# Kernel optimization log

Hardware: AMD Instinct MI355X
Metric: run time of the kernel (lower is better)

## Reference

```python
import jax, jax.numpy as jnp
from jax import lax

D_MODEL = 1024
BATCH = 8
SEQ = 2048
DEPTH = 4
DEC_BATCH = 128
DEC_SEQ = 1
PAST_LEN = 8192

HEAD_DIM = 64
N_HEADS = 8
N_KV = 2
GQA_G = N_HEADS // N_KV
WINDOW = 128
BLK = WINDOW
ROPE_THETA = 10000.0
R_HEADS = 4
R_DK = 128
R_DV = 128
HGRN_CHUNK = 64
ATTN_W = N_HEADS * HEAD_DIM
KV_W = N_KV * HEAD_DIM
R_KW = R_HEADS * R_DK
R_VW = R_HEADS * R_DV
MIX_W = ATTN_W + R_VW
P_IN = ATTN_W + 2 * KV_W + 2 * R_KW + 2 * R_VW
N_MEM = 256
X_HEADS = 4
X_HEAD_DIM = D_MODEL // X_HEADS
D_FF = 2816
CONV_W = 3
EPS = 1e-6


def rms_norm(x, g):
    x32 = x.astype(jnp.float32)
    y = x32 * lax.rsqrt(jnp.mean(x32 * x32, axis=-1, keepdims=True) + EPS)
    return (y * g.astype(jnp.float32)).astype(x.dtype)


def rope(x, pos):
    half = HEAD_DIM // 2
    inv_freq = ROPE_THETA ** (-jnp.arange(half, dtype=jnp.float32) / half)
    ang = pos.astype(jnp.float32)[:, None] * inv_freq[None, :]
    cos = jnp.cos(ang)[None, :, None, :]
    sin = jnp.sin(ang)[None, :, None, :]
    x32 = x.astype(jnp.float32)
    x1, x2 = x32[..., :half], x32[..., half:]
    return jnp.concatenate([x1 * cos - x2 * sin, x2 * cos + x1 * sin], axis=-1).astype(x.dtype)


def sink_attention(q, k, v, mask, sink):
    s = jnp.einsum('...qkgd,...skd->...kgqs', q.astype(jnp.float32), k.astype(jnp.float32)) * (HEAD_DIM ** -0.5)
    s = jnp.where(mask, s, -jnp.inf)
    sk = sink.astype(jnp.float32)[..., None, None]
    m = jnp.maximum(jnp.max(s, axis=-1, keepdims=True), sk)
    p = jnp.exp(s - m)
    p = p / (jnp.sum(p, axis=-1, keepdims=True) + jnp.exp(sk - m))
    return jnp.einsum('...kgqs,...skd->...qkgd', p, v.astype(jnp.float32))


def swa_prompt(q, k, v, sink):
    B, L = q.shape[0], q.shape[1]
    nb = L // BLK
    qb = q.reshape(B, nb, BLK, N_KV, GQA_G, HEAD_DIM)
    pad = ((0, 0), (BLK, 0), (0, 0), (0, 0))
    kp = jnp.pad(k, pad).reshape(B, nb + 1, BLK, N_KV, HEAD_DIM)
    vp = jnp.pad(v, pad).reshape(B, nb + 1, BLK, N_KV, HEAD_DIM)
    kb = jnp.concatenate([kp[:, :-1], kp[:, 1:]], axis=2)
    vb = jnp.concatenate([vp[:, :-1], vp[:, 1:]], axis=2)
    qpos = jnp.arange(nb)[:, None] * BLK + jnp.arange(BLK)[None, :]
    kpos = jnp.arange(nb)[:, None] * BLK - BLK + jnp.arange(2 * BLK)[None, :]
    diff = qpos[:, :, None] - kpos[:, None, :]
    mask = (diff >= 0) & (diff <= WINDOW) & (kpos[:, None, :] >= 0)
    mask = mask[None, :, None, None]
    o = sink_attention(qb, kb, vb, mask, sink.reshape(N_KV, GQA_G))
    return o.reshape(B, L, ATTN_W)


def swa_sample(q, k, v, buf_k, buf_v, pos, sink):
    DB, L = q.shape[0], q.shape[1]
    W = buf_k.shape[1]
    kk = jnp.concatenate([buf_k.astype(k.dtype), k], axis=1)
    vv = jnp.concatenate([buf_v.astype(v.dtype), v], axis=1)
    kpos = jnp.concatenate([pos[0] - W + jnp.arange(W, dtype=jnp.int32), pos])
    diff = pos[:, None] - kpos[None, :]
    mask = (diff >= 0) & (diff <= WINDOW)
    o = sink_attention(q.reshape(DB, L, N_KV, GQA_G, HEAD_DIM), kk, vv, mask, sink.reshape(N_KV, GQA_G))
    return o.reshape(DB, L, ATTN_W)


def hgrn_chunked(q, g, k, v, s0, chunk):
    B, L = q.shape[0], q.shape[1]
    n = L // chunk

    def to_chunks(t):
        return jnp.moveaxis(t.reshape(B, n, chunk, t.shape[2], t.shape[3]), 1, 0)

    tril = jnp.tril(jnp.ones((chunk, chunk), dtype=bool))[None, :, :, None, None]

    def step(S, inp):
        qc, gc, kc, vc = inp
        b = jnp.cumsum(gc, axis=1)
        dec = jnp.exp(jnp.where(tril, b[:, :, None] - b[:, None, :], -jnp.inf))
        att = jnp.einsum('btshk,bshk->bhts', qc[:, :, None] * dec, kc)
        o = jnp.einsum('bhts,bshv->bthv', att, vc) + jnp.einsum('bthk,bhkv->bthv', qc * jnp.exp(b), S)
        b_last = b[:, -1]
        S = jnp.exp(b_last)[..., None] * S + jnp.einsum('bshk,bshv->bhkv', kc * jnp.exp(b_last[:, None] - b), vc)
        return S, o

    S, o = lax.scan(step, s0, (to_chunks(q), to_chunks(g), to_chunks(k), to_chunks(v)))
    o = jnp.moveaxis(o, 0, 1).reshape(B, L, R_HEADS, R_DV)
    return o, S


def hgrn_branch(qr, fr, ir, gr, lb_l, gn_l, s0, chunk):
    B, L = qr.shape[0], qr.shape[1]
    lb = lb_l.reshape(R_HEADS, R_DK)
    z = fr.astype(jnp.float32).reshape(B, L, R_HEADS, R_DK)
    logf = jnp.logaddexp(jnp.log(lb), jnp.log1p(-lb) + jax.nn.log_sigmoid(z))
    k = (1.0 - lb) * jax.nn.sigmoid(-z)
    q = jax.nn.silu(qr.astype(jnp.float32)).reshape(B, L, R_HEADS, R_DK)
    v = ir.astype(jnp.float32).reshape(B, L, R_HEADS, R_DV)
    o, S = hgrn_chunked(q, logf, k, v, s0, chunk)
    o = o * lax.rsqrt(jnp.mean(o * o, axis=-1, keepdims=True) + EPS) * gn_l.astype(jnp.float32).reshape(R_HEADS, R_DV)
    o = o.reshape(B, L, R_VW) * jax.nn.silu(gr.astype(jnp.float32))
    return o, S


def token_mixer(h, pos, w_in_l, w_o_l, sink_l, lb_l, gn_l, s0, chunk, buf_k, buf_v):
    B, L = h.shape[0], h.shape[1]
    proj = h @ w_in_l
    offs = [ATTN_W, ATTN_W + KV_W, ATTN_W + 2 * KV_W, ATTN_W + 2 * KV_W + R_KW,
            ATTN_W + 2 * KV_W + 2 * R_KW, ATTN_W + 2 * KV_W + 2 * R_KW + R_VW]
    qa, ka, va, qr, fr, ir, gr = jnp.split(proj, offs, axis=-1)
    qa = rope(qa.reshape(B, L, N_HEADS, HEAD_DIM), pos)
    ka = rope(ka.reshape(B, L, N_KV, HEAD_DIM), pos)
    va = va.reshape(B, L, N_KV, HEAD_DIM)
    if buf_k is None:
        attn = swa_prompt(qa, ka, va, sink_l)
    else:
        attn = swa_sample(qa, ka, va, buf_k, buf_v, pos, sink_l)
    rec, S = hgrn_branch(qr, fr, ir, gr, lb_l, gn_l, s0, chunk)
    mixed = jnp.concatenate([attn, rec], axis=-1).astype(h.dtype) @ w_o_l
    return mixed, ka, va, S


def cross_attention(h, mk, mv, w_xq_l, w_xo_l):
    B, L = h.shape[0], h.shape[1]
    q = (h @ w_xq_l).reshape(B, L, X_HEADS, X_HEAD_DIM)
    s = jnp.einsum('bqhd,bmhd->bhqm', q.astype(jnp.float32), mk.astype(jnp.float32)) * (X_HEAD_DIM ** -0.5)
    p = jax.nn.softmax(s, axis=-1)
    o = jnp.einsum('bhqm,bmhd->bqhd', p, mv.astype(jnp.float32))
    return o.reshape(B, L, D_MODEL).astype(h.dtype) @ w_xo_l


def conv_ffn(h, w_up_l, conv_w_l, conv_b_l, w_down_l, buf):
    u = h @ w_up_l
    L = u.shape[1]
    up = jnp.concatenate([buf.astype(u.dtype), u], axis=1)
    c = conv_b_l
    for j in range(CONV_W):
        c = c + up[:, j:j + L] * conv_w_l[j]
    a, b = jnp.split(c, 2, axis=-1)
    y = (jax.nn.silu(a) * b) @ w_down_l
    return y, up[:, -(CONV_W - 1):]


def setup_inputs(seed: int = 0) -> dict:
    key = jax.random.key(seed)
    ks = jax.random.split(key, 32)
    nrm = jax.random.normal
    f32 = jnp.float32
    w_buf = min(WINDOW, PAST_LEN)

    def gain(k, shape):
        return 1.0 + 0.05 * nrm(k, shape, f32)

    return {
        'x_prompt': nrm(ks[0], (BATCH, SEQ, D_MODEL), f32),
        'x_sample': nrm(ks[1], (DEC_BATCH, DEC_SEQ, D_MODEL), f32),
        'cache_win_k': nrm(ks[2], (DEPTH, DEC_BATCH, w_buf, N_KV, HEAD_DIM), f32),
        'cache_win_v': nrm(ks[3], (DEPTH, DEC_BATCH, w_buf, N_KV, HEAD_DIM), f32),
        'cache_mem_k': nrm(ks[4], (DEPTH, DEC_BATCH, N_MEM, X_HEADS, X_HEAD_DIM), f32),
        'cache_mem_v': nrm(ks[5], (DEPTH, DEC_BATCH, N_MEM, X_HEADS, X_HEAD_DIM), f32),
        'state_hgrn': 0.3 * nrm(ks[6], (DEPTH, DEC_BATCH, R_HEADS, R_DK, R_DV), f32),
        'cache_ffn_conv': nrm(ks[7], (DEPTH, DEC_BATCH, CONV_W - 1, 2 * D_FF), f32),
        'mem_prompt': nrm(ks[8], (BATCH, N_MEM, D_MODEL), f32),
        'w_in': nrm(ks[9], (DEPTH, D_MODEL, P_IN), f32) * D_MODEL ** -0.5,
        'w_o': nrm(ks[10], (DEPTH, MIX_W, D_MODEL), f32) * MIX_W ** -0.5,
        'attn_sinks': 0.5 * nrm(ks[11], (DEPTH, N_HEADS), f32),
        'lb_logits': 0.5 * nrm(ks[12], (DEPTH, R_KW), f32),
        'hgrn_norm': gain(ks[13], (DEPTH, R_VW)),
        'w_xq': nrm(ks[14], (DEPTH, D_MODEL, D_MODEL), f32) * D_MODEL ** -0.5,
        'w_xk': nrm(ks[15], (DEPTH, D_MODEL, D_MODEL), f32) * D_MODEL ** -0.5,
        'w_xv': nrm(ks[16], (DEPTH, D_MODEL, D_MODEL), f32) * D_MODEL ** -0.5,
        'w_xo': nrm(ks[17], (DEPTH, D_MODEL, D_MODEL), f32) * D_MODEL ** -0.5,
        'w_up': nrm(ks[18], (DEPTH, D_MODEL, 2 * D_FF), f32) * D_MODEL ** -0.5,
        'conv_w': nrm(ks[19], (DEPTH, CONV_W, 2 * D_FF), f32) * CONV_W ** -0.5,
        'conv_b': 0.02 * nrm(ks[20], (DEPTH, 2 * D_FF), f32),
        'w_down': nrm(ks[21], (DEPTH, D_FF, D_MODEL), f32) * D_FF ** -0.5,
        'g_pre_mix': gain(ks[22], (DEPTH, D_MODEL)),
        'g_post_mix': gain(ks[23], (DEPTH, D_MODEL)),
        'g_pre_x': gain(ks[24], (DEPTH, D_MODEL)),
        'g_post_x': gain(ks[25], (DEPTH, D_MODEL)),
        'g_mem': gain(ks[26], (DEPTH, D_MODEL)),
        'g_pre_ffn': gain(ks[27], (DEPTH, D_MODEL)),
        'g_post_ffn': gain(ks[28], (DEPTH, D_MODEL)),
    }


def reference(x_prompt, x_sample, cache_win_k, cache_win_v, cache_mem_k, cache_mem_v, state_hgrn, cache_ffn_conv,
              mem_prompt, w_in, w_o, attn_sinks, lb_logits, hgrn_norm, w_xq, w_xk, w_xv, w_xo, w_up, conv_w, conv_b,
              w_down, g_pre_mix, g_post_mix, g_pre_x, g_post_x, g_mem, g_pre_ffn, g_post_ffn):
    c = jnp.cumsum(jax.nn.softmax(lb_logits.astype(jnp.float32), axis=0), axis=0)
    lb = c - c[0:1]

    xp, xs = x_prompt, x_sample
    Bp, Lp = xp.shape[0], xp.shape[1]
    Ls = xs.shape[1]
    pos_p = jnp.arange(Lp, dtype=jnp.int32)
    pos_s = PAST_LEN + jnp.arange(Ls, dtype=jnp.int32)
    n_keep = min(WINDOW, Lp)
    chunk_p = min(HGRN_CHUNK, Lp)

    wkp, wvp, wks, wvs, mkp, mvp, hsp, hss, cvp, cvs = [], [], [], [], [], [], [], [], [], []
    for l in range(DEPTH):
        mp, kp_, vp_, Sp = token_mixer(rms_norm(xp, g_pre_mix[l]), pos_p, w_in[l], w_o[l], attn_sinks[l], lb[l],
                                       hgrn_norm[l], jnp.zeros((Bp, R_HEADS, R_DK, R_DV), jnp.float32), chunk_p,
                                       None, None)
        xp = xp + rms_norm(mp, g_post_mix[l])
        ms, ks_, vs_, Ss = token_mixer(rms_norm(xs, g_pre_mix[l]), pos_s, w_in[l], w_o[l], attn_sinks[l], lb[l],
                                       hgrn_norm[l], state_hgrn[l].astype(jnp.float32), Ls,
                                       cache_win_k[l], cache_win_v[l])
        xs = xs + rms_norm(ms, g_post_mix[l])
        wkp.append(kp_[:, -n_keep:])
        wvp.append(vp_[:, -n_keep:])
        wks.append(ks_)
# ... rest of the reference not shown
```

## Files before the change

kernel.hip:

```cpp
#include <hip/hip_runtime.h>
#include <cstdio>
#include <cstdint>
#include <cmath>
namespace pg8 {
#define PG8_LAS __attribute__((address_space(3)))
typedef unsigned short bf16_t;
typedef short bf16x8 __attribute__((ext_vector_type(8)));
typedef float f32x4 __attribute__((ext_vector_type(4)));
typedef unsigned u32x4 __attribute__((ext_vector_type(4)));
constexpr int BM = 256, BK = 64, HALF = 128, HTB = HALF * BK * 2  , STAGE_BYTES = 8 * HTB, NXCD = 8, WGM = 8;

__host__ __device__ __forceinline__ int lds_byte(int r, int c) { const int st = (r >> 4) * 2 + (c >> 5), rr = r & 15, cc = c & 31, ob = rr * 64 + cc * 2; return st * 1024 + (ob ^ (((ob >> 9) & 1) << 5)); }
__host__ __device__ __forceinline__ void stage_rc(int b, int& R, int& C) { const int st = b / 1024, sb = b % 1024, swz = sb ^ (((sb >> 9) & 1) << 5); R = (st >> 1) * 16 + swz / 64; C = (st & 1) * 32 + (swz % 64) / 2; }
__host__ __device__ __forceinline__ int perm32(int rho) { const int n = rho >> 4, i = rho & 15; return 8 * (i >> 2) + 4 * n + (i & 3); }

struct Unit { int pm, pn; };
struct Gemm { const bf16_t* A; const bf16_t* Bt; int M, N, K; };

struct StaticOrder {
    int nM, nN, nwg, G, c;
    __host__ __device__ void init(int M, int N, int G_, int c_) { nM = M / BM; nN = N / BM; nwg = nM * nN; G = G_; c = c_; }
    __host__ __device__ bool next(int i, Unit& u) const {
        const long L = (long)i * G + c; if (L >= nwg) return false;
        int wgid = (int)L; { const int q = nwg / NXCD, r = nwg % NXCD, xcd = wgid % NXCD, off = wgid / NXCD; wgid = (xcd < r ? xcd * (q + 1) : r * (q + 1) + (xcd - r) * q) + off; }
// ... 359 lines not shown
                            tp[0] = (bf16_t)(w0 & 0xffffu); tp[256] = (bf16_t)(w0 >> 16); tp[512] = (bf16_t)(w1 & 0xffffu); tp[768] = (bf16_t)(w1 >> 16); } }
        }
    }
};
struct BlockDiagOrder {
    int G, c;
    __device__ __forceinline__ bool next(int i, Unit& u) const { const int L = i * G + c; if (L >= 256) return false; const int layer = L >> 6, r = L & 63; u.pm = layer * 8 + (r & 7); u.pn = layer * 8 + (r >> 3); return true; }
    __device__ __forceinline__ void a_ready(const Unit&) const {}
    __device__ __forceinline__ void done(const Unit&) const {}
};
}
#define XB_TMO      128
#define XB_XCNT(j)  (256  + 64 * (j))
#define XB_XSUB(j)  (1280 + 64 * (j))
#define XB_XGEN(j)  (2304 + 64 * (j))
#define XB_TOP      3328
#define XB_TOPGEN   3392
#define XCD_BAR_WORDS 3456
#define XB_SPIN_CAP (1u << 18)

__device__ __forceinline__ unsigned xb_ld(unsigned* p)              { return __hip_atomic_load(p, __ATOMIC_RELAXED, __HIP_MEMORY_SCOPE_AGENT); }
__device__ __forceinline__ unsigned xb_add(unsigned* p, unsigned v) { return __hip_atomic_fetch_add(p, v, __ATOMIC_RELAXED, __HIP_MEMORY_SCOPE_AGENT); }
__device__ __forceinline__ unsigned xb_xcc_id() { return (unsigned)__builtin_amdgcn_s_getreg((3 << 11) | 20) & 0xFu; }
#define XB_SPIN(cond, bar) do { unsigned _sp = 0; while (cond) { __builtin_amdgcn_s_sleep(1); \
    if ((++_sp & 255u) == 0u) { if (xb_ld(&(bar)[XB_TMO])) break; if (_sp > XB_SPIN_CAP) { atomicAdd(&(bar)[XB_TMO], 1u); break; } } } } while (0)

struct XcdBarrier {
    unsigned* bar; unsigned x;
    volatile LAS unsigned* st;
};

__device__ __forceinline__ XcdBarrier xcd_barrier_post(unsigned* bar, volatile LAS unsigned* st) {
    XcdBarrier b; b.bar = bar; b.x = xb_xcc_id(); b.st = st;
    if (threadIdx.x == 0) (void)xb_add(&bar[XB_XCNT(b.x)], 1u);
    return b;
}
__device__ __forceinline__ void xcd_barrier_complete(unsigned* bar, unsigned x, unsigned& nloc, unsigned& nx) {
    const unsigned G = gridDim.x * gridDim.y * gridDim.z;
    unsigned sum, cnt, mine, sp = 0u;
    for (;;) {
        sum = 0u; cnt = 0u; mine = 0u;
#pragma unroll
        for (unsigned j = 0; j < 16; ++j) { const unsigned c = xb_ld(&bar[XB_XCNT(j)]); sum += c; cnt += (c > 0u) ? 1u : 0u; mine = (j == x) ? c : mine; }
        if (sum == G) break;
        __builtin_amdgcn_s_sleep(1);
        if ((++sp & 255u) == 0u) { if (xb_ld(&bar[XB_TMO])) break; if (sp > XB_SPIN_CAP) { atomicAdd(&bar[XB_TMO], 1u); break; } }
    }
    nloc = mine > 0u ? mine : 1u; nx = cnt > 0u ? cnt : 1u;
}

__device__ __forceinline__ void xcd_barrier(const XcdBarrier& b) {
    asm volatile("s_waitcnt vmcnt(0)" ::: "memory");
    __syncthreads();
    if (threadIdx.x == 0) {
        unsigned* bar = b.bar;
        __builtin_amdgcn_s_waitcnt(0);
        unsigned nloc = b.st[0], nx = b.st[1];
        if (nloc == 0u) { xcd_barrier_complete(bar, b.x, nloc, nx); b.st[0] = nloc; b.st[1] = nx; }
        const unsigned old = xb_add(&bar[XB_XSUB(b.x)], 1u);
        const unsigned gen = old / nloc;
        if (old + 1u == (gen + 1u) * nloc) {
            __builtin_amdgcn_fence(__ATOMIC_RELEASE, "agent");
            asm volatile("s_waitcnt vmcnt(0)" ::: "memory");
            const unsigned og = xb_add(&bar[XB_TOP], 1u);
            const unsigned tg = og / nx;
            if (og + 1u == (tg + 1u) * nx) xb_add(&bar[XB_TOPGEN], 1u);
            else XB_SPIN(xb_ld(&bar[XB_TOPGEN]) == tg, bar);
            __builtin_amdgcn_fence(__ATOMIC_ACQUIRE, "agent");
            xb_add(&bar[XB_XGEN(b.x)], 1u);
            asm volatile("s_waitcnt vmcnt(0)" ::: "memory");
        } else {
            XB_SPIN(xb_ld(&bar[XB_XGEN(b.x)]) == gen, bar);
            __builtin_amdgcn_fence(__ATOMIC_ACQUIRE, "agent");
            asm volatile("s_waitcnt vmcnt(0)" ::: "memory");
        }
    }
    __syncthreads();
}

struct Frame {
    LAS unsigned char* lds;
    volatile LAS unsigned* MISC;
    unsigned* ctl;
    int tid, lane, wave, G, gw, ngw;
    const float* const* in; float* out; unsigned char* ws;
};
#define IN_XP 0
#define IN_XS 1
#define IN_CWK 2
#define IN_CWV 3
#define IN_CMK 4
#define IN_CMV 5
#define IN_SH 6
#define IN_CFC 7
#define IN_MEM 8
#define IN_WIN 9
#define IN_WO 10
#define IN_SINK 11
#define IN_LBL 12
#define IN_HN 13
#define IN_WXQ 14
#define IN_WXK 15
#define IN_WXV 16
#define IN_WXO 17
#define IN_WUP 18
#define IN_CW 19
#define IN_CB 20
#define IN_WDN 21
#define IN_GPM 22
#define IN_GQM 23
#define IN_GPX 24
#define IN_GQX 25
#define IN_GMEM 26
#define IN_GPF 27
#define IN_GQF 28

__device__ __forceinline__ void p0_transpose_item(const float* W, int K, int N, bf16* WT, int row_off, LAS float* scr, int item, int lane, const float* gk = nullptr, bf16* WTT = nullptr) {
    const int nblk = N / 32, kb = item / nblk, nb = item % nblk, k0 = 64 * kb, n0 = 32 * nb;
#pragma unroll 8
    for (int i = 0; i < 32; ++i) { const int kk = 2 * i + (lane >> 5); scr[kk * 33 + (lane & 31)] = W[(size_t)(k0 + kk) * N + n0 + (lane & 31)]; }
    LDS_WAIT(); asm volatile("" ::: "memory");
    const int c = lane & 7;
    float g8[8];
    if (gk) { const f32x4 a_ = *(const f32x4*)(gk + k0 + 8 * c), b_ = *(const f32x4*)(gk + k0 + 8 * c + 4); g8[0] = a_.x; g8[1] = a_.y; g8[2] = a_.z; g8[3] = a_.w; g8[4] = b_.x; g8[5] = b_.y; g8[6] = b_.z; g8[7] = b_.w; } else {
#pragma unroll
        for (int e = 0; e < 8; ++e) g8[e] = 1.f; }
#pragma unroll
    for (int j = 0; j < 4; ++j) { const int n = (lane >> 3) + 8 * j; const LAS float* s = scr + (8 * c) * 33 + n;
        v4u o; o.x = cvtpk(s[0 * 33] * g8[0], s[1 * 33] * g8[1]); o.y = cvtpk(s[2 * 33] * g8[2], s[3 * 33] * g8[3]); o.z = cvtpk(s[4 * 33] * g8[4], s[5 * 33] * g8[5]); o.w = cvtpk(s[6 * 33] * g8[6], s[7 * 33] * g8[7]);
        *(GAS v4u*)(WT + (size_t)(row_off + n0 + n) * K + k0 + 8 * c) = o;
        if (WTT) { const int nn = n0 + n, kk_ = k0 + 8 * c; *(GAS v4u*)(WTT + ((size_t)((nn >> 4) * (K >> 5) + (kk_ >> 5)) * 64 + ((kk_ & 31) >> 3) * 16 + (nn & 15)) * 8) = o; } }
    LDS_WAIT(); asm volatile("" ::: "memory");
}
__device__ __forceinline__ void row_load(const float* p, int lane, f32x4 (&v)[4]) {
    const GAS f32x4* r = (const GAS f32x4*)p + lane;
#pragma unroll
    for (int j = 0; j < 4; ++j) v[j] = r[64 * j];
}
__device__ __forceinline__ float row_ss(const f32x4 (&v)[4]) {
    float s = 0.f;
#pragma unroll
    for (int j = 0; j < 4; ++j) s += (v[j].x * v[j].x + v[j].y * v[j].y) + (v[j].z * v[j].z + v[j].w * v[j].w);
    return wave_sum(s);
}
__device__ __forceinline__ void row_store_bf16(bf16* p, int lane, const f32x4 (&v)[4]) {
    GAS unsigned long long* o8 = (GAS unsigned long long*)p + lane;
#pragma unroll
    for (int j = 0; j < 4; ++j) o8[64 * j] = (unsigned long long)pk2(v[j].x, v[j].y) | ((unsigned long long)pk2(v[j].z, v[j].w) << 32);
}
__device__ __forceinline__ void row_store_f32(float* p, int lane, const f32x4 (&v)[4]) {
    GAS f32x4* r = (GAS f32x4*)p + lane;
#pragma unroll
    for (int j = 0; j < 4; ++j) r[64 * j] = v[j];
}

__device__ __forceinline__ void p0_prologue(Frame& F) {
    LAS float* scr = (LAS float*)(F.lds + RING_OFF + F.wave * 16384);
    unsigned char* ws = F.ws;
    constexpr int I_IN = 16 * (PIN / 32), I_SQ = 16 * (DM / 32), I_UP = 16 * (UPW / 32), I_DN = (DFF / 64) * (DM / 32);
    constexpr int I_LAYER = I_IN + 5 * I_SQ + I_UP + I_DN;
    for (int it = F.gw; it < DEPTH * I_LAYER; it += F.ngw) {
        const int l = it / I_LAYER; int r = it % I_LAYER;
        if (r < I_IN) { p0_transpose_item(F.in[IN_WIN] + (size_t)l * DM * PIN, DM, PIN, (bf16*)(ws + WS_WIN) + (size_t)l * PIN * DM, 0, scr, r, F.lane); continue; } r -= I_IN;
        if (r < I_SQ) { p0_transpose_item(F.in[IN_WO] + (size_t)l * DM * DM, DM, DM, (bf16*)(ws + WS_WO) + (size_t)l * DM * DM, 0, scr, r, F.lane); continue; } r -= I_SQ;
        if (r < I_SQ) { p0_transpose_item(F.in[IN_WXQ] + (size_t)l * DM * DM, DM, DM, (bf16*)(ws + WS_WXQ) + (size_t)l * DM * DM, 0, scr, r, F.lane, F.in[IN_GPX] + l * DM); continue; } r -= I_SQ;
        if (r < I_SQ) { p0_transpose_item(F.in[IN_WXK] + (size_t)l * DM * DM, DM, DM, (bf16*)(ws + WS_WXKV) + (size_t)l * 2 * DM * DM, 0, scr, r, F.lane); continue; } r -= I_SQ;
        if (r < I_SQ) { p0_transpose_item(F.in[IN_WXV] + (size_t)l * DM * DM, DM, DM, (bf16*)(ws + WS_WXKV) + (size_t)l * 2 * DM * DM, DM, scr, r, F.lane); continue; } r -= I_SQ;
        if (r < I_SQ) { p0_transpose_item(F.in[IN_WXO] + (size_t)l * DM * DM, DM, DM, (bf16*)(ws + WS_WXO) + (size_t)l * DM * DM, 0, scr, r, F.lane); continue; } r -= I_SQ;
        if (r < I_UP) { p0_transpose_item(F.in[IN_WUP] + (size_t)l * DM * UPW, DM, UPW, (bf16*)(ws + WS_WUP) + (size_t)l * UPW * DM, 0, scr, r, F.lane, F.in[IN_GPF] + l * DM); continue; } r -= I_UP;
        p0_transpose_item(F.in[IN_WDN] + (size_t)l * DFF * DM, DFF, DM, (bf16*)(ws + WS_WDN) + (size_t)l * DM * DFF, 0, scr, r, F.lane);
    }
    {
        f32x4 g[4]; row_load(F.in[IN_GPM], F.lane, g);
        for (int m = F.gw; m < MR; m += F.ngw) {
            const float* src = (m < MP) ? F.in[IN_XP] + (size_t)m * DM : F.in[IN_XS] + (size_t)(m - MP) * DM;
            f32x4 v[4]; row_load(src, F.lane, v);
            row_store_bf16((bf16*)(ws + WS_X) + (size_t)m * DM, F.lane, v);
            const float r = rsqrtf(row_ss(v) * (1.f / DM) + EPS);
#pragma unroll
            for (int j = 0; j < 4; ++j) v[j] = v[j] * r * g[j];
            row_store_bf16((bf16*)(ws + WS_XN) + (size_t)m * DM, F.lane, v);
        }
    }
    for (int m = F.gw; m < NB * NMEM; m += F.ngw) {
        f32x4 v[4]; row_load(F.in[IN_MEM] + (size_t)m * DM, F.lane, v);
        const float r = rsqrtf(row_ss(v) * (1.f / DM) + EPS);
        for (int l = 0; l < DEPTH; ++l) { f32x4 g[4], o[4]; row_load(F.in[IN_GMEM] + (size_t)l * DM, F.lane, g);
#pragma unroll
            for (int j = 0; j < 4; ++j) o[j] = v[j] * r * g[j];
            row_store_bf16((bf16*)(ws + WS_MEMN) + ((size_t)l * 2048 + m) * DM, F.lane, o); }
    }
    {
        float* cs = (float*)(ws + WS_TAB + TAB_COS); float* sn = (float*)(ws + WS_TAB + TAB_SIN); float* lbt = (float*)(ws + WS_TAB + TAB_LB);
        const int gt = blockIdx.x * NTHR + F.tid; constexpr int nt = GRID * NTHR;
        for (int i = gt; i < 2049 * 32; i += nt) { const int p = i >> 5, d = i & 31; const double pos = (p == 2048) ? (double)PAST : (double)p;
            const double inv = pow(10000.0, -(double)d / 32.0); const double a = pos * inv; cs[i] = (float)cos(a); sn[i] = (float)sin(a); }
        for (int c = gt; c < 512; c += nt) { float z[DEPTH], mx = -1e30f;
            for (int l = 0; l < DEPTH; ++l) { z[l] = F.in[IN_LBL][l * 512 + c]; mx = fmaxf(mx, z[l]); }
            float s = 0.f; for (int l = 0; l < DEPTH; ++l) { z[l] = expf(z[l] - mx); s += z[l]; }
            float cum = 0.f, c0 = 0.f; for (int l = 0; l < DEPTH; ++l) { cum += z[l] / s; if (l == 0) c0 = cum; lbt[l * 512 + c] = cum - c0; } }
    }
}

__device__ __forceinline__ void row_load_bf16(const bf16* p, int lane, f32x4 (&v)[4]) {
    const GAS v2u* r = (const GAS v2u*)p + lane;
#pragma unroll
    for (int j = 0; j < 4; ++j) { const v2u w = r[64 * j]; v[j] = (f32x4){bflo(w.x), bfhi(w.x), bflo(w.y), bfhi(w.y)}; }
}
__device__ __forceinline__ void norm_row(Frame& F, int m, f32x4 (&y)[4], f32x4 (&x)[4], const f32x4 (&gq)[4], const f32x4 (&gp)[4], bool final_, bool xn_) {
    unsigned char* ws = F.ws;
    const float r = rsqrtf(row_ss(y) * (1.f / DM) + EPS);
#pragma unroll
    for (int j = 0; j < 4; ++j) x[j] = x[j] + y[j] * r * gq[j];
    if (final_) { float* o = (m < MP) ? F.out + O_YP + (size_t)m * DM : F.out + O_YS + (size_t)(m - MP) * DM; row_store_f32(o, F.lane, x); }
    else {
        row_store_bf16((bf16*)(ws + WS_X) + (size_t)m * DM, F.lane, x);
        const float r2 = rsqrtf(row_ss(x) * (1.f / DM) + EPS);
        if (xn_) {
#pragma unroll
            for (int j = 0; j < 4; ++j) x[j] = x[j] * r2 * gp[j];
            row_store_bf16((bf16*)(ws + WS_XN) + (size_t)m * DM, F.lane, x);
        } else if (F.lane == 0) ((float*)(ws + WS_RS))[m] = r2;
    }
}
__device__ __forceinline__ void norm_phase(Frame& F, const float* gpost, const float* gpre, bool final_) {
    unsigned char* ws = F.ws;
    f32x4 gq[4], gp[4]; row_load(gpost, F.lane, gq); row_load(gpre ? gpre : gpost, F.lane, gp);
    const bool xn_ = gpre != nullptr;
    const bf16* Y = (const bf16*)(ws + WS_Y); const bf16* X = (const bf16*)(ws + WS_X);
    for (int m = F.gw; m < MR; m += 2 * F.ngw) {
        const int m2 = m + F.ngw; const bool two = m2 < MR;
        f32x4 y0[4], x0[4], y1[4], x1[4];
        row_load_bf16(Y + (size_t)m * DM, F.lane, y0); row_load_bf16(X + (size_t)m * DM, F.lane, x0);
        if (two) { row_load_bf16(Y + (size_t)m2 * DM, F.lane, y1); row_load_bf16(X + (size_t)m2 * DM, F.lane, x1); }
        norm_row(F, m, y0, x0, gq, gp, final_, xn_);
        if (two) norm_row(F, m2, y1, x1, gq, gp, final_, xn_);
    }
}

__device__ __forceinline__ void unpack8(const v4u w, float (&f)[8]) {
    f[0] = bflo(w.x); f[1] = bfhi(w.x); f[2] = bflo(w.y); f[3] = bfhi(w.y); f[4] = bflo(w.z); f[5] = bfhi(w.z); f[6] = bflo(w.w); f[7] = bfhi(w.w);
}
__device__ __forceinline__ void load8f(const float* p, float (&f)[8]) { const f32x4 a = *(const f32x4*)p, b = *(const f32x4*)(p + 4); f[0] = a.x; f[1] = a.y; f[2] = a.z; f[3] = a.w; f[4] = b.x; f[5] = b.y; f[6] = b.z; f[7] = b.w; }

__device__ __forceinline__ void conv_phase(Frame& F, int l) {
    unsigned char* ws = F.ws;
    const bf16* U = (const bf16*)(ws + WS_U); bf16* Gb = (bf16*)(ws + WS_G);
    const float* cw = F.in[IN_CW] + (size_t)l * 3 * UPW; const float* cb = F.in[IN_CB] + (size_t)l * UPW;
    const float* cfc = F.in[IN_CFC] + (size_t)l * DB * 2 * UPW;
    const int gt = blockIdx.x * NTHR + F.tid; constexpr int nthr = GRID * NTHR;
    constexpr int NCG = DFF / 8;
    constexpr int RG = 8;
    constexpr int N_P = (MP / RG) * NCG, N_S = MS * NCG;
    for (int it = gt; it < N_P + N_S; it += nthr) {
        const bool samp = it >= N_P; const int it2 = samp ? it - N_P : it;
        const int rg = it2 / NCG, cg = it2 % NCG, c0 = cg * 8;
        float wa[3][8], wb[3][8], ba[8], bb[8];
#pragma unroll
        for (int j = 0; j < 3; ++j) { load8f(cw + j * UPW + c0, wa[j]); load8f(cw + j * UPW + DFF + c0, wb[j]); }
        load8f(cb + c0, ba); load8f(cb + DFF + c0, bb);
        if (samp) {
            const int m0 = MP + rg; const float* c = cfc + (size_t)rg * 2 * UPW;
            float a2[8], a1[8], b2[8], b1[8], a0[8], b0[8];
            load8f(c + c0, a2); load8f(c + DFF + c0, b2); load8f(c + UPW + c0, a1); load8f(c + UPW + DFF + c0, b1);
            unpack8(*(const v4u*)(U + (size_t)m0 * UPW + c0), a0); unpack8(*(const v4u*)(U + (size_t)m0 * UPW + DFF + c0), b0);
            float o[8];
#pragma unroll
            for (int e = 0; e < 8; ++e) { const float a = ba[e] + wa[0][e] * a2[e] + wa[1][e] * a1[e] + wa[2][e] * a0[e]; const float b = bb[e] + wb[0][e] * b2[e] + wb[1][e] * b1[e] + wb[2][e] * b0[e]; o[e] = siluf_(a) * b; }
            *(v4u*)(Gb + (size_t)m0 * DFF + c0) = (v4u){cvtpk(o[0], o[1]), cvtpk(o[2], o[3]), cvtpk(o[4], o[5]), cvtpk(o[6], o[7])};
        } else {
            const int m0 = rg * RG; const bool first = (m0 % SEQ) == 0;
            v4u ra[RG + 2], rb[RG + 2];
#pragma unroll
            for (int r = 0; r < RG + 2; ++r) { const int mm = (first && r < 2) ? m0 : m0 + r - 2;
                ra[r] = *(const v4u*)(U + (size_t)mm * UPW + c0); rb[r] = *(const v4u*)(U + (size_t)mm * UPW + DFF + c0); }
            if (first) { ra[0] = (v4u){0u, 0u, 0u, 0u}; ra[1] = ra[0]; rb[0] = ra[0]; rb[1] = ra[0]; }
            float a2[8], a1[8], b2[8], b1[8];
            unpack8(ra[0], a2); unpack8(ra[1], a1); unpack8(rb[0], b2); unpack8(rb[1], b1);
#pragma unroll
            for (int r = 0; r < RG; ++r) {
                float a0[8], b0[8], o[8]; unpack8(ra[r + 2], a0); unpack8(rb[r + 2], b0);
#pragma unroll
                for (int e = 0; e < 8; ++e) { const float a = ba[e] + wa[0][e] * a2[e] + wa[1][e] * a1[e] + wa[2][e] * a0[e]; const float b = bb[e] + wb[0][e] * b2[e] + wb[1][e] * b1[e] + wb[2][e] * b0[e];
                    o[e] = siluf_(a) * b; a2[e] = a1[e]; a1[e] = a0[e]; b2[e] = b1[e]; b1[e] = b0[e]; }
                *(v4u*)(Gb + (size_t)(m0 + r) * DFF + c0) = (v4u){cvtpk(o[0], o[1]), cvtpk(o[2], o[3]), cvtpk(o[4], o[5]), cvtpk(o[6], o[7])};
            }
        }
    }
    float* ocp = F.out + O_CP + (size_t)l * NB * 2 * UPW; float* ocs = F.out + O_CS + (size_t)l * DB * 2 * UPW;
    for (int i = gt; i < NB * 2 * UPW; i += nthr) { const int b = i / (2 * UPW), j = (i / UPW) % 2, c = i % UPW; ocp[i] = bf2f(U[(size_t)(b * SEQ + SEQ - 2 + j) * UPW + c]); }
    for (int i = gt; i < DB * 2 * UPW; i += nthr) { const int s = i / (2 * UPW), j = (i / UPW) % 2, c = i % UPW;
        ocs[i] = (j == 0) ? cfc[(size_t)s * 2 * UPW + UPW + c] : bf2f(U[(size_t)(MP + s) * UPW + c]); }
}

__device__ __forceinline__ void xattn_unit_sample(Frame& F, int l, int s, int h) {
    unsigned char* ws = F.ws; const bf16* QX = (const bf16*)(ws + WS_QX); bf16* OX = (bf16*)(ws + WS_OX);
    const int lane = F.lane, wave = F.wave, m = MP + s;
    LAS float* scl = (LAS float*)(F.lds + RING_OFF); LAS float* part = scl + 256;
    const v2u qw = *(const v2u*)(QX + (size_t)m * DM + h * 256 + 4 * lane);
    const f32x4 q = {bflo(qw.x), bfhi(qw.x), bflo(qw.y), bfhi(qw.y)};
    const GAS f32x4* CK = (const GAS f32x4*)(F.in[IN_CMK] + ((size_t)(l * DB + s) * 256 + 32 * wave) * DM + h * 256) + lane;
    const GAS f32x4* CV = (const GAS f32x4*)(F.in[IN_CMV] + ((size_t)(l * DB + s) * 256 + 32 * wave) * DM + h * 256) + lane;
    LDS_BAR();
    {
        f32x4 k[32];
#pragma unroll
        for (int i = 0; i < 32; ++i) k[i] = CK[(size_t)i * (DM / 4)];
#pragma unroll
        for (int i = 0; i < 32; ++i) { const float d = wave_sum((k[i].x * q.x + k[i].y * q.y) + (k[i].z * q.z + k[i].w * q.w)); if (lane == 0) scl[32 * wave + i] = d; }
    }
    f32x4 v[32];
#pragma unroll
    for (int i = 0; i < 32; ++i) v[i] = CV[(size_t)i * (DM / 4)];
    LDS_BAR();
    float mx, inv;
    { const float s0 = scl[lane], s1 = scl[64 + lane], s2 = scl[128 + lane], s3 = scl[192 + lane];
      mx = wave_max(fmaxf(fmaxf(s0, s1), fmaxf(s2, s3)));
      inv = 1.f / wave_sum((exp2f(s0 - mx) + exp2f(s1 - mx)) + (exp2f(s2 - mx) + exp2f(s3 - mx))); }
    f32x4 o = {0.f, 0.f, 0.f, 0.f};
#pragma unroll
    for (int i = 0; i < 32; ++i) { const float p = exp2f(scl[32 * wave + i] - mx); o = o + v[i] * p; }
    *(LAS f32x4*)(part + wave * 256 + 4 * lane) = o;
    LDS_BAR();
    if (F.tid < 256) { float t = 0.f;
#pragma unroll
        for (int w = 0; w < 8; ++w) t += part[w * 256 + F.tid];
        OX[(size_t)m * DM + h * 256 + F.tid] = (bf16)(cvtpk(t * inv, 0.f) & 0xffffu); }
}

__device__ __forceinline__ void hgrn_unit_sample(Frame& F, int l, int s) {
    unsigned char* ws = F.ws; const bf16* P = (const bf16*)(ws + WS_PROJ); bf16* MIX = (bf16*)(ws + WS_MIX); const float* LFp = (const float*)(ws + WS_LF);
    const int lane = F.lane, wave = F.wave, m = MP + s, hd = wave >> 1, kh = wave & 1, vq = lane & 31, kp = lane >> 5;
    LAS float* wl = (LAS float*)(F.lds + RING_OFF + 102400 + wave * 2048);
    LAS f32x4* red = (LAS f32x4*)(F.lds + RING_OFF + 98304);
    LDS_BAR();
    { const int k = 64 * kh + lane; wl[lane] = exp2f(LFp[(size_t)m * 512 + hd * 128 + k]); wl[64 + lane] = bf2f(P[(size_t)m * PIN + C_FR + hd * 128 + k]); wl[128 + lane] = bf2f(P[(size_t)m * PIN + C_QR + hd * 128 + k]); }
    LDS_WAIT(); asm volatile("" ::: "memory");
    const v2u vw = *(const v2u*)(P + (size_t)m * PIN + C_IR + hd * 128 + 4 * vq);
    const f32x4 vv = {bflo(vw.x), bfhi(vw.x), bflo(vw.y), bfhi(vw.y)};
// ... 581 lines not shown
#define EN_NORM 1
#endif
#ifndef EN_PROLOG
#define EN_PROLOG 1
#endif
#ifndef EN_UP
#define EN_UP 1
#endif
#ifndef EN_WO
#define EN_WO 1
#endif
#ifndef EN_XATTN
#define EN_XATTN 1
#endif
#ifndef EN_XO
#define EN_XO 1
#endif
#ifndef EN_XQ
#define EN_XQ 1
#endif
#ifndef HGRN_NAIVE
#define HGRN_NAIVE 0
#endif
#ifndef DUP_PROLOG
#define DUP_PROLOG 0
#endif
#ifndef DUP_UP
#define DUP_UP 0
#endif
#ifndef DUP_WO
#define DUP_WO 0
#endif
#ifndef DUP_DOWN
#define DUP_DOWN 0
#endif
#ifndef DUP_P1
#define DUP_P1 0
#endif
#ifndef DUP_SWA
#define DUP_SWA 0
#endif
#ifndef DUP_SMP
#define DUP_SMP 0
#endif
#ifndef DUP_XP
#define DUP_XP 0
#endif
#ifndef DUP_XS
#define DUP_XS 0
#endif
#ifndef DUP_MIXB
#define DUP_MIXB 0
#endif
#ifndef DUP_MIX
#define DUP_MIX 0
#endif
#ifndef DUP_XATTN
#define DUP_XATTN 0
#endif
#ifndef DUP_CONV
#define DUP_CONV 0
#endif
#ifndef DUP_INPROJ
#define DUP_INPROJ 0
#endif
constexpr int N_PHASES = 2 + 13 * DEPTH;

struct Args { const float* in[29]; float* out; unsigned char* ws; int ph_lo, ph_hi; };

__global__ void __launch_bounds__(NTHR, 2) mk_fwd(Args args) {
    extern __shared__ __attribute__((aligned(16))) unsigned char lds[];
    Frame F;
    F.lds = (LAS unsigned char*)lds;
    F.MISC = (volatile LAS unsigned*)(F.lds + MISC_OFF);
    F.tid = threadIdx.x; F.lane = F.tid & 63; F.wave = __builtin_amdgcn_readfirstlane(F.tid >> 6);
    F.G = gridDim.x; F.gw = blockIdx.x * NWAVES + F.wave; F.ngw = F.G * NWAVES;
    F.ws = args.ws; F.out = args.out; F.ctl = (unsigned*)(args.ws + WS_CTL);
    F.in = args.in;
    for (int u = F.tid; u < (LDS_BYTES - LDSCTL_OFF) / 4; u += NTHR) ((LAS unsigned*)(F.lds + LDSCTL_OFF))[u] = 0u;
    __syncthreads();
    XcdBarrier bar = xcd_barrier_post(F.ctl + CW_BAR, F.MISC + 8);
    const int lo = args.ph_lo, hi = args.ph_hi;
    unsigned char* ws = args.ws; int bx = blockIdx.x;
#define FRESH() do { bx = blockIdx.x; F.lane = (int)__builtin_amdgcn_mbcnt_hi(~0u, __builtin_amdgcn_mbcnt_lo(~0u, 0u)); F.tid = F.wave * 64 + F.lane; asm volatile("" : "+s"(ws), "+v"(F.tid), "+v"(F.lane), "+s"(F.wave), "+s"(F.gw), "+s"(bx)); F.ws = ws; } while (0)
#define IN(k) (lo <= (k) && (k) < hi)
#define SEAM(k) do { if (IN((k) + 1)) xcd_barrier(bar); } while (0)
    LAS float* wl = (LAS float*)(F.lds + RING_OFF + 102400 + F.wave * 2048);

    if (EN_PROLOG && IN(0)) { _Pragma("unroll 1") for (int rep_ = 0; rep_ <= DUP_PROLOG; ++rep_) { FRESH(); p0_prologue(F); } SEAM(0); }
    if (EN_MEMKV && IN(1)) { FRESH();
        pg8::Gemm g{(const pg8::bf16_t*)(ws + WS_MEMN), (const pg8::bf16_t*)(ws + WS_WXKV), DEPTH * 2048, DEPTH * 2048, DM};
        pg8::BlockDiagOrder S{F.G, bx};
        pg8::EpiMemKV E{F.out + O_MKP, F.out + O_MVP, (pg8::bf16_t*)(ws + WS_MK), (pg8::bf16_t*)(ws + WS_MVT)};
        pg8::gemm_phase<pg8::EpiMemKV, pg8::BlockDiagOrder, true, true>(F.lds + RING_OFF, g, S, E, F.wave);
        SEAM(1);
    }
    for (int l = 0; l < DEPTH; ++l) {
        const int pb = 2 + 13 * l;
        if (EN_INPROJ && IN(pb + 0)) { FRESH();
            pg8::Gemm g{(const pg8::bf16_t*)(ws + WS_XN), (const pg8::bf16_t*)(ws + WS_WIN) + (size_t)l * PIN * DM, MT, PIN, DM};
            pg8::StaticOrder S; S.init(MT, PIN, F.G, bx);
            pg8::EpiProj E{(pg8::bf16_t*)(ws + WS_PROJ), (float*)(ws + WS_LF), (const float*)(ws + WS_TAB + TAB_LB) + l * 512, (pg8::bf16_t*)(ws + WS_HQ), (pg8::bf16_t*)(ws + WS_HK), (pg8::bf16_t*)(ws + WS_HV), (float*)(ws + WS_HLF)};
            _Pragma("unroll 1") for (int rep_ = 0; rep_ <= DUP_INPROJ; ++rep_) pg8::gemm_phase<pg8::EpiProj, pg8::StaticOrder, true, true>(F.lds + RING_OFF, g, S, E, F.wave);
            SEAM(pb + 0);
        }
        if (EN_MIX && IN(pb + 1)) { FRESH();
          _Pragma("unroll 1") for (int rep_ = 0; rep_ <= DUP_MIX; ++rep_) { FRESH();
            _Pragma("unroll 1") for (int r2_ = 0; r2_ <= DUP_P1; ++r2_) { FRESH(); for (int u = bx; u < NB * 4 * 8; u += F.G) hgrn_pass1(F, l, u >> 5, (u >> 3) & 3, u & 7); }
            _Pragma("unroll 1") for (int r2_ = 0; r2_ <= DUP_SWA; ++r2_) { FRESH(); for (int u = bx; u < NB * 2 * 16; u += F.G) swa_unit_prompt(F, l, u >> 5, (u >> 4) & 1, u & 15); }
            _Pragma("unroll 1") for (int r2_ = 0; r2_ <= DUP_SMP; ++r2_) { FRESH(); if (bx < DB) hgrn_unit_sample(F, l, bx); else if (bx < 2 * DB) swa_unit_sample(F, l, bx - DB); }
          }
            SEAM(pb + 1);
        }
        if (EN_MIX && IN(pb + 2)) { FRESH();
            _Pragma("unroll 1") for (int rep_ = 0; rep_ <= DUP_MIXB; ++rep_) { FRESH(); for (int u = bx; u < NB * 4 * 8; u += F.G) hgrn_pass2(F, l, u >> 5, (u >> 3) & 3, u & 7); }
            SEAM(pb + 2);
        }
        if (EN_WO && IN(pb + 3)) { FRESH();
            sample_slice_gemm<DM>(F, (const bf16*)(ws + WS_MIX) + (size_t)MP * DM, (const bf16*)(ws + WS_WO) + (size_t)l * DM * DM, nullptr, (bf16*)(ws + WS_Y), 1.f);
            pg8::Gemm g{(const pg8::bf16_t*)(ws + WS_MIX), (const pg8::bf16_t*)(ws + WS_WO) + (size_t)l * DM * DM, MP, DM, DM};
            pg8::StaticOrder S; S.init(MP, DM, F.G, bx);
            pg8::EpiB16 E{(pg8::bf16_t*)(ws + WS_Y), DM, 1.0f, nullptr};
            _Pragma("unroll 1") for (int rep_ = 0; rep_ <= DUP_WO; ++rep_) pg8::gemm_phase<pg8::EpiB16, pg8::StaticOrder, true, true>(F.lds + RING_OFF, g, S, E, F.wave);
            SEAM(pb + 3);
        }
        if (EN_NORM && IN(pb + 4)) { FRESH(); norm_phase(F, F.in[IN_GQM] + l * DM, nullptr, false); SEAM(pb + 4); }
        if (EN_XQ && IN(pb + 5)) { FRESH();
            sample_slice_gemm<DM>(F, (const bf16*)(ws + WS_X) + (size_t)MP * DM, (const bf16*)(ws + WS_WXQ) + (size_t)l * DM * DM, nullptr, (bf16*)(ws + WS_QX), 0.0625f * 1.4426950408889634f, (const float*)(ws + WS_RS) + MP);
            pg8::Gemm g{(const pg8::bf16_t*)(ws + WS_X), (const pg8::bf16_t*)(ws + WS_WXQ) + (size_t)l * DM * DM, MP, DM, DM};
            pg8::StaticOrder S; S.init(MP, DM, F.G, bx);
            pg8::EpiB16 E{(pg8::bf16_t*)(ws + WS_QX), DM, 0.0625f * 1.4426950408889634f, (const float*)(ws + WS_RS)};
            pg8::gemm_phase<pg8::EpiB16, pg8::StaticOrder, true, true>(F.lds + RING_OFF, g, S, E, F.wave);
            SEAM(pb + 5);
        }
        if (EN_XATTN && IN(pb + 6)) { FRESH();
          _Pragma("unroll 1") for (int rep_ = 0; rep_ <= DUP_XATTN; ++rep_) { FRESH();
            if (bx & 1) for (int u = bx; u < DB * 4; u += F.G) xattn_unit_sample(F, l, u >> 2, u & 3);
            _Pragma("unroll 1") for (int r2_ = 0; r2_ <= DUP_XP; ++r2_) { FRESH(); for (int u = bx; u < NB * 4 * 8; u += F.G) xattn_unit_prompt(F, l, u >> 5, (u >> 3) & 3, u & 7); }
            if (!(bx & 1)) for (int u = bx; u < DB * 4; u += F.G) xattn_unit_sample(F, l, u >> 2, u & 3);
            _Pragma("unroll 1") for (int r2_ = 0; r2_ < DUP_XS; ++r2_) { FRESH(); for (int u = bx; u < DB * 4; u += F.G) xattn_unit_sample(F, l, u >> 2, u & 3); }
          }
            SEAM(pb + 6);
        }
        if (EN_XO && IN(pb + 7)) { FRESH();
            sample_slice_gemm<DM>(F, (const bf16*)(ws + WS_OX) + (size_t)MP * DM, (const bf16*)(ws + WS_WXO) + (size_t)l * DM * DM, nullptr, (bf16*)(ws + WS_Y), 1.f);
            pg8::Gemm g{(const pg8::bf16_t*)(ws + WS_OX), (const pg8::bf16_t*)(ws + WS_WXO) + (size_t)l * DM * DM, MP, DM, DM};
            pg8::StaticOrder S; S.init(MP, DM, F.G, bx);
            pg8::EpiB16 E{(pg8::bf16_t*)(ws + WS_Y), DM, 1.0f, nullptr};
            pg8::gemm_phase<pg8::EpiB16, pg8::StaticOrder, true, true>(F.lds + RING_OFF, g, S, E, F.wave);
            SEAM(pb + 7);
        }
        if (EN_NORM && IN(pb + 8)) { FRESH(); norm_phase(F, F.in[IN_GQX] + l * DM, nullptr, false); SEAM(pb + 8); }
        if (EN_UP && IN(pb + 9)) { FRESH();
            pg8::Gemm g{(const pg8::bf16_t*)(ws + WS_X), (const pg8::bf16_t*)(ws + WS_WUP) + (size_t)l * UPW * DM, MT, UPW, DM};
            pg8::StaticOrder S; S.init(MT, UPW, F.G, bx);
            pg8::EpiB16 E{(pg8::bf16_t*)(ws + WS_U), UPW, 1.0f, (const float*)(ws + WS_RS)};
            _Pragma("unroll 1") for (int rep_ = 0; rep_ <= DUP_UP; ++rep_) pg8::gemm_phase<pg8::EpiB16, pg8::StaticOrder, true, true>(F.lds + RING_OFF, g, S, E, F.wave);
            SEAM(pb + 9);
        }
        if (EN_CONV && IN(pb + 10)) { FRESH(); _Pragma("unroll 1") for (int rep_ = 0; rep_ <= DUP_CONV; ++rep_) { FRESH(); conv_phase(F, l); } SEAM(pb + 10); }
        if (EN_DOWN && IN(pb + 11)) { FRESH();
            sample_slice_gemm<DFF>(F, (const bf16*)(ws + WS_G) + (size_t)MP * DFF, (const bf16*)(ws + WS_WDN) + (size_t)l * DM * DFF, nullptr, (bf16*)(ws + WS_Y), 1.f);
            pg8::Gemm g{(const pg8::bf16_t*)(ws + WS_G), (const pg8::bf16_t*)(ws + WS_WDN) + (size_t)l * DM * DFF, MP, DM, DFF};
            pg8::StaticOrder S; S.init(MP, DM, F.G, bx);
            pg8::EpiB16 E{(pg8::bf16_t*)(ws + WS_Y), DM, 1.0f, nullptr};
            _Pragma("unroll 1") for (int rep_ = 0; rep_ <= DUP_DOWN; ++rep_) pg8::gemm_phase<pg8::EpiB16, pg8::StaticOrder, true, true>(F.lds + RING_OFF, g, S, E, F.wave);
            SEAM(pb + 11);
        }
        if (EN_NORM && IN(pb + 12)) { FRESH(); norm_phase(F, F.in[IN_GQF] + l * DM, F.in[IN_GPM] + (l + 1 < DEPTH ? l + 1 : 0) * DM, l == DEPTH - 1); SEAM(pb + 12); }
    }
#undef IN
#undef SEAM
}

extern "C" void kernel_launch(void* const* d_in, const int* in_sizes, int n_in, void* d_out, int out_size, void* d_ws, size_t ws_size, hipStream_t stream) {
    static int grid = 0;
    if (grid == 0) {
        if (n_in != 29 || (size_t)out_size != O_END || ws_size < WS_END) { fprintf(stderr, "kernel_launch: unexpected shapes (n_in %d out %d ws %zu need %zu)\n", n_in, out_size, ws_size, (size_t)WS_END); grid = -1; return; }
        int dev = 0, cus = 0, per_cu = 0;
        if (hipGetDevice(&dev) != hipSuccess || hipDeviceGetAttribute(&cus, hipDeviceAttributeMultiprocessorCount, dev) != hipSuccess) { grid = -1; return; }
        if (hipFuncSetAttribute((const void*)mk_fwd, hipFuncAttributeMaxDynamicSharedMemorySize, LDS_BYTES) != hipSuccess) { fprintf(stderr, "kernel_launch: hipFuncSetAttribute failed\n"); grid = -1; return; }
        if (hipOccupancyMaxActiveBlocksPerMultiprocessor(&per_cu, (const void*)mk_fwd, NTHR, LDS_BYTES) != hipSuccess || per_cu < 1) fprintf(stderr, "kernel_launch: occupancy query says %d\n", per_cu);
        (void)hipGetLastError();
        if (cus < GRID) { fprintf(stderr, "kernel_launch: %d CUs; this kernel needs %d (one resident workgroup per CU)\n", cus, GRID); grid = -1; return; }
        grid = GRID;
    }
    if (grid < 0) return;
    if (hipMemsetAsync((char*)d_ws + WS_CTL, 0, CTL_ZERO_BYTES, stream) != hipSuccess) return;
    Args a{};
    for (int i = 0; i < 29; ++i) a.in[i] = (const float*)d_in[i];
    a.out = (float*)d_out; a.ws = (unsigned char*)d_ws;
#if MK_PER_PHASE
    for (int p = 0; p < N_PHASES; ++p) { a.ph_lo = p; a.ph_hi = p + 1; hipLaunchKernelGGL(mk_fwd, dim3(grid), dim3(NTHR), LDS_BYTES, stream, a); }
#else
    a.ph_lo = 0; a.ph_hi = N_PHASES; hipLaunchKernelGGL(mk_fwd, dim3(grid), dim3(NTHR), LDS_BYTES, stream, a);
#endif
}
```

Before: 3.631 ms.

## Remap persistent block indices to XCD-contiguous virtual CU order for locality

Adds a virtual CU index that regroups block IDs so consecutive work units land on the same XCD (blocks are dispatched round-robin across the 8 XCDs). Norm rows, conv row groups, HGRN/SWA prompt units and cross-attention prompt units are now assigned by this index in contiguous chunks instead of strided by block ID. The aim is better L2 locality, since neighbouring rows and units on one XCD can share cached data. The sample/prompt interleave parity in cross-attention also switches to bit 3 of the block ID. This hardcodes the 65-row norm chunk and assumes GRID divides evenly, which risks load imbalance or missed rows if those assumptions break.

Result: no change. 3.580 ms (-1.4%).

```diff
diff --git a/kernel.hip b/kernel.hip
--- a/kernel.hip
+++ b/kernel.hip
@@ -465,7 +465,7 @@
     LAS unsigned char* lds;
     volatile LAS unsigned* MISC;
     unsigned* ctl;
-    int tid, lane, wave, G, gw, ngw;
+    int tid, lane, wave, G, gw, ngw, vcu;
     const float* const* in; float* out; unsigned char* ws;
 };
 #define IN_XP 0
@@ -611,8 +611,9 @@
     f32x4 gq[4], gp[4]; row_load(gpost, F.lane, gq); row_load(gpre ? gpre : gpost, F.lane, gp);
     const bool xn_ = gpre != nullptr;
     const bf16* Y = (const bf16*)(ws + WS_Y); const bf16* X = (const bf16*)(ws + WS_X);
-    for (int m = F.gw; m < MR; m += 2 * F.ngw) {
-        const int m2 = m + F.ngw; const bool two = m2 < MR;
+    const int rbeg = F.vcu * 65, rend = (rbeg + 65 < MR) ? rbeg + 65 : MR;
+    for (int m = rbeg + F.wave; m < rend; m += 16) {
+        const int m2 = m + 8; const bool two = m2 < rend;
         f32x4 y0[4], x0[4], y1[4], x1[4];
         row_load_bf16(Y + (size_t)m * DM, F.lane, y0); row_load_bf16(X + (size_t)m * DM, F.lane, x0);
         if (two) { row_load_bf16(Y + (size_t)m2 * DM, F.lane, y1); row_load_bf16(X + (size_t)m2 * DM, F.lane, x1); }
@@ -635,9 +636,13 @@
     constexpr int NCG = DFF / 8;
     constexpr int RG = 8;
     constexpr int N_P = (MP / RG) * NCG, N_S = MS * NCG;
-    for (int it = gt; it < N_P + N_S; it += nthr) {
-        const bool samp = it >= N_P; const int it2 = samp ? it - N_P : it;
-        const int rg = it2 / NCG, cg = it2 % NCG, c0 = cg * 8;
+    constexpr int PER_BLK = (MP / RG / GRID) * NCG;
+    for (int j = F.tid; j < PER_BLK + (N_S + GRID - 1) / GRID; j += NTHR) {
+        const bool samp = j >= PER_BLK;
+        int rg, cg;
+        if (!samp) { rg = F.vcu * (MP / RG / GRID) + j / NCG; cg = j % NCG; }
+        else { const int is_ = (j - PER_BLK) * GRID + (int)blockIdx.x; if (is_ >= N_S) continue; rg = is_ / NCG; cg = is_ % NCG; }
+        const int c0 = cg * 8;
         float wa[3][8], wb[3][8], ba[8], bb[8];
 #pragma unroll
         for (int j = 0; j < 3; ++j) { load8f(cw + j * UPW + c0, wa[j]); load8f(cw + j * UPW + DFF + c0, wb[j]); }
@@ -1385,7 +1390,7 @@
     XcdBarrier bar = xcd_barrier_post(F.ctl + CW_BAR, F.MISC + 8);
     const int lo = args.ph_lo, hi = args.ph_hi;
     unsigned char* ws = args.ws; int bx = blockIdx.x;
-#define FRESH() do { bx = blockIdx.x; F.lane = (int)__builtin_amdgcn_mbcnt_hi(~0u, __builtin_amdgcn_mbcnt_lo(~0u, 0u)); F.tid = F.wave * 64 + F.lane; asm volatile("" : "+s"(ws), "+v"(F.tid), "+v"(F.lane), "+s"(F.wave), "+s"(F.gw), "+s"(bx)); F.ws = ws; } while (0)
+#define FRESH() do { bx = blockIdx.x; F.vcu = (bx & 7) * (GRID / 8) + (bx >> 3); F.lane = (int)__builtin_amdgcn_mbcnt_hi(~0u, __builtin_amdgcn_mbcnt_lo(~0u, 0u)); F.tid = F.wave * 64 + F.lane; asm volatile("" : "+s"(ws), "+v"(F.tid), "+v"(F.lane), "+s"(F.wave), "+s"(F.gw), "+s"(bx), "+s"(F.vcu)); F.ws = ws; } while (0)
 #define IN(k) (lo <= (k) && (k) < hi)
 #define SEAM(k) do { if (IN((k) + 1)) xcd_barrier(bar); } while (0)
     LAS float* wl = (LAS float*)(F.lds + RING_OFF + 102400 + F.wave * 2048);
@@ -1409,14 +1414,14 @@
         }
         if (EN_MIX && IN(pb + 1)) { FRESH();
           _Pragma("unroll 1") for (int rep_ = 0; rep_ <= DUP_MIX; ++rep_) { FRESH();
-            _Pragma("unroll 1") for (int r2_ = 0; r2_ <= DUP_P1; ++r2_) { FRESH(); for (int u = bx; u < NB * 4 * 8; u += F.G) hgrn_pass1(F, l, u >> 5, (u >> 3) & 3, u & 7); }
-            _Pragma("unroll 1") for (int r2_ = 0; r2_ <= DUP_SWA; ++r2_) { FRESH(); for (int u = bx; u < NB * 2 * 16; u += F.G) swa_unit_prompt(F, l, u >> 5, (u >> 4) & 1, u & 15); }
+            _Pragma("unroll 1") for (int r2_ = 0; r2_ <= DUP_P1; ++r2_) { FRESH(); for (int u = F.vcu; u < NB * 4 * 8; u += F.G) hgrn_pass1(F, l, u >> 5, (u >> 3) & 3, u & 7); }
+            _Pragma("unroll 1") for (int r2_ = 0; r2_ <= DUP_SWA; ++r2_) { FRESH(); for (int u = F.vcu; u < NB * 2 * 16; u += F.G) swa_unit_prompt(F, l, u >> 5, (u >> 4) & 1, u & 15); }
             _Pragma("unroll 1") for (int r2_ = 0; r2_ <= DUP_SMP; ++r2_) { FRESH(); if (bx < DB) hgrn_unit_sample(F, l, bx); else if (bx < 2 * DB) swa_unit_sample(F, l, bx - DB); }
           }
             SEAM(pb + 1);
         }
         if (EN_MIX && IN(pb + 2)) { FRESH();
-            _Pragma("unroll 1") for (int rep_ = 0; rep_ <= DUP_MIXB; ++rep_) { FRESH(); for (int u = bx; u < NB * 4 * 8; u += F.G) hgrn_pass2(F, l, u >> 5, (u >> 3) & 3, u & 7); }
+            _Pragma("unroll 1") for (int rep_ = 0; rep_ <= DUP_MIXB; ++rep_) { FRESH(); for (int u = F.vcu; u < NB * 4 * 8; u += F.G) hgrn_pass2(F, l, u >> 5, (u >> 3) & 3, u & 7); }
             SEAM(pb + 2);
         }
         if (EN_WO && IN(pb + 3)) { FRESH();
@@ -1438,9 +1443,9 @@
         }
         if (EN_XATTN && IN(pb + 6)) { FRESH();
           _Pragma("unroll 1") for (int rep_ = 0; rep_ <= DUP_XATTN; ++rep_) { FRESH();
-            if (bx & 1) for (int u = bx; u < DB * 4; u += F.G) xattn_unit_sample(F, l, u >> 2, u & 3);
-            _Pragma("unroll 1") for (int r2_ = 0; r2_ <= DUP_XP; ++r2_) { FRESH(); for (int u = bx; u < NB * 4 * 8; u += F.G) xattn_unit_prompt(F, l, u >> 5, (u >> 3) & 3, u & 7); }
-            if (!(bx & 1)) for (int u = bx; u < DB * 4; u += F.G) xattn_unit_sample(F, l, u >> 2, u & 3);
+            if ((bx >> 3) & 1) for (int u = bx; u < DB * 4; u += F.G) xattn_unit_sample(F, l, u >> 2, u & 3);
+            _Pragma("unroll 1") for (int r2_ = 0; r2_ <= DUP_XP; ++r2_) { FRESH(); for (int u = F.vcu; u < NB * 4 * 8; u += F.G) xattn_unit_prompt(F, l, u >> 5, (u >> 3) & 3, u & 7); }
+            if (!((bx >> 3) & 1)) for (int u = bx; u < DB * 4; u += F.G) xattn_unit_sample(F, l, u >> 2, u & 3);
             _Pragma("unroll 1") for (int r2_ = 0; r2_ < DUP_XS; ++r2_) { FRESH(); for (int u = bx; u < DB * 4; u += F.G) xattn_unit_sample(F, l, u >> 2, u & 3); }
           }
             SEAM(pb + 6);
```
